# Kernel optimization log

Measured on AMD Instinct MI355X. Metric: run time of the kernel, lower is better.

## Reference

```python
import math
import jax, jax.numpy as jnp
from jax import lax

D_MODEL = 2048
BATCH = 4
SEQ = 2048
DEPTH = 4

N_EVEN = (DEPTH + 1) // 2
N_ODD = DEPTH // 2
BLOCK = 128
ROPE_THETA = 10000.0
NORM_EPS = 1e-6

A_HEAD_DIM = 128
A_HEADS = D_MODEL // 2 // A_HEAD_DIM
A_WIDTH = A_HEADS * A_HEAD_DIM
A_PATTERNS = ((128, 1), (512, 4), (2048, 16))
B_WIDTH = D_MODEL // 2
B_BLOCKS = 8
B_BLOCK_DIM = B_WIDTH // B_BLOCKS
B_CONV = 4
LRU_C = 8.0
EVEN_IN = 3 * A_WIDTH + 2 * B_WIDTH
EVEN_MIX = A_WIDTH + B_WIDTH

C_HEAD_DIM = 64
C_HEADS = D_MODEL // 2 // C_HEAD_DIM
C_KV_HEADS = C_HEADS // 8
C_GROUP = C_HEADS // C_KV_HEADS
C_WIDTH = C_HEADS * C_HEAD_DIM
C_KV_WIDTH = C_KV_HEADS * C_HEAD_DIM
C_WINDOW = 128
D_WIDTH = D_MODEL // 2
D_GROUP_DIM = 16
D_GROUPS = D_WIDTH // D_GROUP_DIM
D_STATE = 64
ODD_IN = C_WIDTH + 2 * C_KV_WIDTH + D_WIDTH
ODD_MIX = C_WIDTH + D_WIDTH

D_FF = ((8 * D_MODEL // 3 + 127) // 128) * 128
FFN_CONV = 3


F32 = jnp.float32


def rmsnorm(x, g):
    x32 = x.astype(F32)
    y = x32 * lax.rsqrt(jnp.mean(x32 * x32, axis=-1, keepdims=True) + NORM_EPS)
    return (y * g.astype(F32)).astype(x.dtype)


def modulate(h, shift, scale):
    return (h.astype(F32) * (1.0 + scale[:, None]) + shift[:, None]).astype(h.dtype)


def rope(x, positions):
    half = x.shape[-1] // 2
    inv = ROPE_THETA ** (-jnp.arange(half, dtype=F32) / half)
    ang = positions.astype(F32)[..., None] * inv
    cos, sin = jnp.cos(ang)[:, :, None, :], jnp.sin(ang)[:, :, None, :]
    x1, x2 = x[..., :half].astype(F32), x[..., half:].astype(F32)
    return jnp.concatenate([x1 * cos - x2 * sin, x2 * cos + x1 * sin], axis=-1)


def causal_dwconv(x, w, b):
    k, s = w.shape[0], x.shape[1]
    xp = jnp.pad(x, ((0, 0), (k - 1, 0), (0, 0)))
    out = b
    for i in range(k):
        out = out + w[i] * xp[:, i:i + s]
    return out


def linear_scan(a, b):
    def combine(l, r):
        al, bl = l
        ar, br = r
        return ar * al, ar * bl + br
    _, h = lax.associative_scan(combine, (a, b), axis=1)
    return h


def banded_window_attention(q, k, v, max_dist):
    n, r, l, dh = q.shape
    blk = min(BLOCK, l)
    nb = l // blk
    pad = -(-max_dist // blk) * blk
    span = pad + blk
    kp = jnp.pad(k.astype(F32), ((0, 0), (pad, 0), (0, 0)))
    vp = jnp.pad(v.astype(F32), ((0, 0), (pad, 0), (0, 0)))
    idx = jnp.arange(nb)[:, None] * blk + jnp.arange(span)[None, :]
    kb, vb = kp[:, idx], vp[:, idx]
    qb = q.astype(F32).reshape(n, r, nb, blk, dh)
    s = jnp.einsum('nrbqd,nbkd->nrbqk', qb, kb) * (dh ** -0.5)
    qi = jnp.arange(blk)[:, None]
    kj = jnp.arange(span)[None, :]
    dist = qi + pad - kj
    kpos = jnp.arange(nb)[:, None, None] * blk + kj[None] - pad
    valid = (dist >= 0) & (dist <= max_dist) & (kpos >= 0)
    s = jnp.where(valid, s, -jnp.inf)
    m = jnp.max(s, axis=-1, keepdims=True)
    p = jnp.exp(s - m)
    den = jnp.sum(p, axis=-1)
    o = jnp.einsum('nrbqk,nbkd->nrbqd', p, vb) / den[..., None]
    lse = m[..., 0] + jnp.log(den)
    return o.reshape(n, r, l, dh), lse.reshape(n, r, l)


def dilated_window_attention(q, k, v):
    b, s, h, dh = q.shape
    outs, lses = [], []
    for window, dil in A_PATTERNS:
        l = s // dil
        def to_sub(t):
            return t.reshape(b, l, dil, h, dh).transpose(0, 2, 3, 1, 4).reshape(b * dil * h, l, dh)
        o, lse = banded_window_attention(to_sub(q)[:, None], to_sub(k), to_sub(v), window // dil)
        outs.append(o.reshape(b, dil, h, l, dh).transpose(0, 3, 1, 2, 4).reshape(b, s, h, dh))
        lses.append(lse.reshape(b, dil, h, l).transpose(0, 3, 1, 2).reshape(b, s, h))
    w = jax.nn.softmax(jnp.stack(lses, axis=0), axis=0)
    return jnp.einsum('pbsh,pbshd->bshd', w, jnp.stack(outs, axis=0))


def rg_lru(xb, conv_w, conv_b, ga_w, ga_b, gx_w, gx_b, lam):
    b, s, _ = xb.shape
    xc = causal_dwconv(xb.astype(F32), conv_w.astype(F32), conv_b.astype(F32))
    xh = xc.reshape(b, s, B_BLOCKS, B_BLOCK_DIM)
    r = jax.nn.sigmoid(jnp.einsum('bshi,hij->bshj', xh, ga_w.astype(F32)).reshape(b, s, B_WIDTH) + ga_b.astype(F32))
    i = jax.nn.sigmoid(jnp.einsum('bshi,hij->bshj', xh, gx_w.astype(F32)).reshape(b, s, B_WIDTH) + gx_b.astype(F32))
    log_a = -LRU_C * r * jax.nn.softplus(-lam.astype(F32))
    a = jnp.exp(log_a)
    mult = jnp.sqrt(-jnp.expm1(2.0 * log_a))
    return linear_scan(a, mult * (i * xc))


def sink_window_attention(q, k, v, sinks):
    b, s, _, dh = q.shape
    qg = q.reshape(b, s, C_KV_HEADS, C_GROUP, dh).transpose(0, 2, 3, 1, 4).reshape(b * C_KV_HEADS, C_GROUP, s, dh)
    kg = k.transpose(0, 2, 1, 3).reshape(b * C_KV_HEADS, s, dh)
    vg = v.transpose(0, 2, 1, 3).reshape(b * C_KV_HEADS, s, dh)
    o, lse = banded_window_attention(qg, kg, vg, C_WINDOW - 1)
    sink = sinks.astype(F32).reshape(1, C_KV_HEADS, C_GROUP, 1)
    keep = jax.nn.sigmoid(lse.reshape(b, C_KV_HEADS, C_GROUP, s) - sink)
    o = o.reshape(b, C_KV_HEADS, C_GROUP, s, dh) * keep[..., None]
    return o.transpose(0, 3, 1, 2, 4).reshape(b, s, C_WIDTH)


def s5_ssm(u, a_re, a_im, b_re, b_im, c_re, c_im, d_skip, log_dt, glu_w, glu_b):
    b, s, _ = u.shape
    u32 = u.astype(F32).reshape(b, s, D_GROUPS, D_GROUP_DIM)
    lam = lax.complex(a_re.astype(F32), a_im.astype(F32))
    dt = jnp.exp(log_dt.astype(F32))[:, None]
    a_bar = jnp.exp(lam * dt)
    b_mat = lax.complex(b_re.astype(F32), b_im.astype(F32))
    b_bar = ((a_bar - 1.0) / lam)[..., None] * b_mat
    bu = jnp.einsum('bsgc,gpc->bsgp', u32.astype(jnp.complex64), b_bar)
    state = linear_scan(jnp.broadcast_to(a_bar, bu.shape), bu)
    c_mat = lax.complex(c_re.astype(F32), c_im.astype(F32))
    y = jnp.einsum('bsgp,gcp->bsgc', state, c_mat).real + d_skip.astype(F32).reshape(D_GROUPS, D_GROUP_DIM) * u32
    z = jax.nn.gelu(y.reshape(b, s, D_WIDTH))
    return z * jax.nn.sigmoid(z @ glu_w.astype(F32) + glu_b.astype(F32))


def even_mixer(h, positions, w_in, conv_w, conv_b, ga_w, ga_b, gx_w, gx_b, lam, w_out):
    b, s, _ = h.shape
    proj = h @ w_in
    q, k, v, xb, yb = jnp.split(proj, [A_WIDTH, 2 * A_WIDTH, 3 * A_WIDTH, 3 * A_WIDTH + B_WIDTH], axis=-1)
    q = rope(q.reshape(b, s, A_HEADS, A_HEAD_DIM), positions)
    k = rope(k.reshape(b, s, A_HEADS, A_HEAD_DIM), positions)
    attn = dilated_window_attention(q, k, v.reshape(b, s, A_HEADS, A_HEAD_DIM)).reshape(b, s, A_WIDTH)
    lru = rg_lru(xb, conv_w, conv_b, ga_w, ga_b, gx_w, gx_b, lam) * jax.nn.gelu(yb.astype(F32))
    return jnp.concatenate([attn, lru], axis=-1).astype(h.dtype) @ w_out


def odd_mixer(h, positions, w_in, sinks, a_re, a_im, b_re, b_im, c_re, c_im, d_skip, log_dt, glu_w, glu_b, w_out):
    b, s, _ = h.shape
    proj = h @ w_in
    q, k, v, u = jnp.split(proj, [C_WIDTH, C_WIDTH + C_KV_WIDTH, C_WIDTH + 2 * C_KV_WIDTH], axis=-1)
    q = rope(q.reshape(b, s, C_HEADS, C_HEAD_DIM), positions)
    k = rope(k.reshape(b, s, C_KV_HEADS, C_HEAD_DIM), positions)
    attn = sink_window_attention(q, k, v.reshape(b, s, C_KV_HEADS, C_HEAD_DIM), sinks)
    ssm = s5_ssm(u, a_re, a_im, b_re, b_im, c_re, c_im, d_skip, log_dt, glu_w, glu_b)
    return jnp.concatenate([attn, ssm], axis=-1).astype(h.dtype) @ w_out


def conv_ffn(h, w_in, conv_w, conv_b, w_out):
    u = causal_dwconv((h @ w_in).astype(F32), conv_w.astype(F32), conv_b.astype(F32))
    g, v = jnp.split(u, 2, axis=-1)
    return (jax.nn.gelu(g) * v).astype(h.dtype) @ w_out


def setup_inputs(seed: int = 0) -> dict:
    key = jax.random.key(seed)
    ks = iter(jax.random.split(key, 48))

    def nrm(shape, scale):
        return scale * jax.random.normal(next(ks), shape, F32)

    def unif(shape, lo, hi):
        return jax.random.uniform(next(ks), shape, F32, lo, hi)

    x = nrm((BATCH, SEQ, D_MODEL), 1.0)
    c = nrm((BATCH, D_MODEL), 1.0)
    positions = (jax.random.randint(next(ks), (BATCH, 1), 0, 1024, dtype=jnp.int32)
                 + jnp.arange(SEQ, dtype=jnp.int32)[None, :])
    gate_offset = jnp.repeat(jnp.array([0.0, 0.0, 1.0, 0.0, 0.0, 1.0], F32), D_MODEL)
    ada_w = nrm((DEPTH, D_MODEL, 6 * D_MODEL), 0.1 * D_MODEL ** -0.5)
    ada_b = nrm((DEPTH, 6 * D_MODEL), 0.02) + gate_offset
    norm_mix = 1.0 + nrm((DEPTH, D_MODEL), 0.05)
    norm_ffn = 1.0 + nrm((DEPTH, D_MODEL), 0.05)
    norm_final = 1.0 + nrm((D_MODEL,), 0.05)

    ev_w_in = nrm((N_EVEN, D_MODEL, EVEN_IN), D_MODEL ** -0.5)
    ev_conv_w = nrm((N_EVEN, B_CONV, B_WIDTH), B_CONV ** -0.5)
    ev_conv_b = nrm((N_EVEN, B_WIDTH), 0.02)
    ev_gate_a_w = nrm((N_EVEN, B_BLOCKS, B_BLOCK_DIM, B_BLOCK_DIM), B_BLOCK_DIM ** -0.5)
    ev_gate_a_b = nrm((N_EVEN, B_WIDTH), 0.02)
    ev_gate_x_w = nrm((N_EVEN, B_BLOCKS, B_BLOCK_DIM, B_BLOCK_DIM), B_BLOCK_DIM ** -0.5)
    ev_gate_x_b = nrm((N_EVEN, B_WIDTH), 0.02)
    a_pow_c = unif((N_EVEN, B_WIDTH), 0.9, 0.999)
    a_base = a_pow_c ** (1.0 / LRU_C)
    ev_lambda = jnp.log(a_base) - jnp.log1p(-a_base)
    ev_w_out = nrm((N_EVEN, EVEN_MIX, D_MODEL), EVEN_MIX ** -0.5)

    od_w_in = nrm((N_ODD, D_MODEL, ODD_IN), D_MODEL ** -0.5)
    od_sinks = 3.0 + nrm((N_ODD, C_HEADS), 1.0)
    od_a_re = -0.5 + nrm((N_ODD, D_GROUPS, D_STATE), 0.01)
    od_a_im = math.pi * jnp.arange(D_STATE, dtype=F32) + nrm((N_ODD, D_GROUPS, D_STATE), 0.01)
    od_b_re = nrm((N_ODD, D_GROUPS, D_STATE, D_GROUP_DIM), (2.0 * D_GROUP_DIM) ** -0.5)
    od_b_im = nrm((N_ODD, D_GROUPS, D_STATE, D_GROUP_DIM), (2.0 * D_GROUP_DIM) ** -0.5)
# ... rest of the reference not shown
```

## Files before the change

### kernel.hip

```cpp
#include <hip/hip_runtime.h>
#include <cstdio>
#include <cstdint>
namespace pg8 {
#define PG8_LAS __attribute__((address_space(3)))
typedef unsigned short bf16_t;
typedef short bf16x8 __attribute__((ext_vector_type(8)));
typedef float f32x4 __attribute__((ext_vector_type(4)));
typedef unsigned u32x4 __attribute__((ext_vector_type(4)));
typedef unsigned u32x2 __attribute__((ext_vector_type(2)));
constexpr int BM = 256, BK = 64, HALF = 128, HTB = HALF * BK * 2  , STAGE_BYTES = 8 * HTB, NXCD = 8, WGM = 8;

__host__ __device__ __forceinline__ int lds_byte(int r, int c) { const int st = (r >> 4) * 2 + (c >> 5), rr = r & 15, cc = c & 31, ob = rr * 64 + cc * 2; return st * 1024 + (ob ^ (((ob >> 9) & 1) << 5)); }
__host__ __device__ __forceinline__ void stage_rc(int b, int& R, int& C) { const int st = b / 1024, sb = b % 1024, swz = sb ^ (((sb >> 9) & 1) << 5); R = (st >> 1) * 16 + swz / 64; C = (st & 1) * 32 + (swz % 64) / 2; }
__host__ __device__ __forceinline__ int perm32(int rho) { const int n = rho >> 4, i = rho & 15; return 8 * (i >> 2) + 4 * n + (i & 3); }

struct Unit { int pm, pn, ro, nar; };
struct Gemm { const bf16_t* A; const bf16_t* Bt; int M, N, K; };

struct StaticOrder {
    int nM, nN, nwg, G, c, nsplit;
    __host__ __device__ __forceinline__ void init(int M, int N, int G_, int c_, int nsplit_ = 0) { nM = M / BM; nN = N / BM; nwg = nM * nN; G = G_; c = c_; nsplit = nsplit_; }
    __host__ __device__ __forceinline__ bool next(int i, Unit& u) const {
        const long L = (long)i * G + c; if (L >= nwg + nsplit) return false;
        int wgid = (int)L; u.ro = 0; u.nar = 0;
// ... 41 lines not shown
    bf16_t* O; int ldc;
    __device__ __forceinline__ void operator()(const f32x4 (&acc)[2][2][4][2], const Unit& u, int wr, int wc, int fr, int fq) const {
        const int row0 = u.pm * BM + u.ro + wr * 64 + fr, col0 = u.pn * BM + wc * 32 + 8 * fq;
#pragma unroll
        for (int ai = 0; ai < 2; ++ai)
#pragma unroll
            for (int m = 0; m < 4; ++m) { if (ai == 1 && u.nar) break; bf16_t* rowp = O + (size_t)(row0 + ai * HALF + m * 16) * ldc + col0;
#pragma unroll
                for (int bj = 0; bj < 2; ++bj) *(u32x4*)(rowp + bj * HALF) = pack8(acc[ai][bj][m][0], acc[ai][bj][m][1]); }
    }
};

struct EpiEvenIn {
    static constexpr bool PERM = true, AFTER_DRAIN = false;
    bf16_t *Q; const float *cosT, *sinT; float qscale; PG8_LAS const unsigned char* ssb; const float* cv; PG8_LAS float* rtab;
    __device__ __forceinline__ void operator()(const f32x4 (&acc)[2][2][4][2], const Unit& u, int wr, int wc, int fr, int fq) const {
        const int row0 = u.pm * BM + u.ro + wr * 64 + fr;
        f32x4 cv4[2][2];
#pragma unroll
        for (int bj = 0; bj < 2; ++bj)
#pragma unroll
            for (int n = 0; n < 2; ++n) cv4[bj][n] = *(const f32x4*)(cv + (size_t)(u.pm >> 3) * 5120 + u.pn * BM + bj * HALF + wc * 32 + 8 * fq + 4 * n);
        build_rtab(ssb, rtab, wr, wc, fr, fq);
        float rr8[2][4];
#pragma unroll
        for (int ai = 0; ai < 2; ++ai)
#pragma unroll
            for (int m = 0; m < 4; ++m) rr8[ai][m] = rtab[u.ro + wr * 64 + ai * HALF + m * 16 + fr];
        if (u.pn < 8) {
            bf16_t* dst = Q + (size_t)(u.pn >> 2) * (8u << 20); const float sc = (u.pn < 4) ? qscale : 1.0f;
            const int head = (u.pn & 3) * 2 + (wc >> 1), i0 = (wc & 1) * 32 + 8 * fq;
#pragma unroll
            for (int ai = 0; ai < 2; ++ai) { if (ai == 1 && u.nar) break;
#pragma unroll
              for (int mh = 0; mh < 2; ++mh) {
                f32x4 cs[2][4];
#pragma unroll
                for (int m2 = 0; m2 < 2; ++m2) { const int m = m2; const size_t tr = (size_t)(row0 + ai * HALF + (2 * mh + m2) * 16) * 64 + i0;
                    cs[m][0] = *(const f32x4*)(cosT + tr); cs[m][1] = *(const f32x4*)(cosT + tr + 4); cs[m][2] = *(const f32x4*)(sinT + tr); cs[m][3] = *(const f32x4*)(sinT + tr + 4); }
#pragma unroll
                for (int m2 = 0; m2 < 2; ++m2) { const int m = 2 * mh + m2; const int row = row0 + ai * HALF + m * 16; const float rrm = rr8[ai][m];
                    const f32x4 c0 = cs[m2][0], c1 = cs[m2][1], s0 = cs[m2][2], s1 = cs[m2][3];
                    const f32x4 a0 = acc[ai][0][m][0] * rrm + cv4[0][0], a1 = acc[ai][0][m][1] * rrm + cv4[0][1], b0 = acc[ai][1][m][0] * rrm + cv4[1][0], b1 = acc[ai][1][m][1] * rrm + cv4[1][1];
                    const f32x4 o10 = (a0 * c0 - b0 * s0) * sc, o11 = (a1 * c1 - b1 * s1) * sc, o20 = (b0 * c0 + a0 * s0) * sc, o21 = (b1 * c1 + a1 * s1) * sc;
                    bf16_t* rp = dst + (size_t)row * 1024 + head * 128 + i0;
                    *(u32x4*)(rp) = pack8(o10, o11); *(u32x4*)(rp + 64) = pack8(o20, o21); } } }
        } else {
            const int sel = (u.pn - 8) >> 2; bf16_t* dst = Q + (size_t)(u.pn >> 2) * (8u << 20); const int col0 = (u.pn & 3) * 256 + wc * 32 + 8 * fq;
#pragma unroll
            for (int ai = 0; ai < 2; ++ai)
#pragma unroll
                for (int m = 0; m < 4; ++m) { if (ai == 1 && u.nar) break; bf16_t* rowp = dst + (size_t)(row0 + ai * HALF + m * 16) * 1024 + col0; const float rrm = rr8[ai][m];
#pragma unroll
                    for (int bj = 0; bj < 2; ++bj) { f32x4 v0 = acc[ai][bj][m][0] * rrm + cv4[bj][0], v1 = acc[ai][bj][m][1] * rrm + cv4[bj][1];
                        if (sel == 2) { v0 = gelu4(v0); v1 = gelu4(v1); }
                        *(u32x4*)(rowp + bj * HALF) = pack8(v0, v1); } }
        }
    }
};

struct EpiOddIn {
    static constexpr bool PERM = true, AFTER_DRAIN = false;
    bf16_t *Q, *K, *V, *U; const float *cosT, *sinT; float qscale; PG8_LAS const unsigned char* ssb; const float* cv; PG8_LAS float* rtab;
    __device__ __forceinline__ void operator()(const f32x4 (&acc)[2][2][4][2], const Unit& u, int wr, int wc, int fr, int fq) const {
        const int row0 = u.pm * BM + u.ro + wr * 64 + fr;
        f32x4 cv4[2][2];
#pragma unroll
        for (int bj = 0; bj < 2; ++bj)
#pragma unroll
            for (int n = 0; n < 2; ++n) cv4[bj][n] = *(const f32x4*)(cv + (size_t)(u.pm >> 3) * 2304 + u.pn * BM + bj * HALF + wc * 32 + 8 * fq + 4 * n);
        build_rtab(ssb, rtab, wr, wc, fr, fq);
        float rr8[2][4];
#pragma unroll
        for (int ai = 0; ai < 2; ++ai)
#pragma unroll
            for (int m = 0; m < 4; ++m) rr8[ai][m] = rtab[u.ro + wr * 64 + ai * HALF + m * 16 + fr];
        if (u.pn < 4 || (u.pn == 4 && wc < 2)) {
            const bool isq = u.pn < 4; const float sc = isq ? qscale : 1.0f;
            bf16_t* dst = isq ? Q + (u.pn * 4 + wc) * 64 : K + wc * 64; const int pitch = isq ? 1024 : 128;
#pragma unroll
            for (int ai = 0; ai < 2; ++ai) { if (ai == 1 && u.nar) break;
#pragma unroll
              for (int mh = 0; mh < 2; ++mh) {
                f32x4 cs[2][4];
#pragma unroll
                for (int m2 = 0; m2 < 2; ++m2) { const int m = m2; const size_t tr = (size_t)(row0 + ai * HALF + (2 * mh + m2) * 16) * 32 + 8 * fq;
                    cs[m][0] = *(const f32x4*)(cosT + tr); cs[m][1] = *(const f32x4*)(cosT + tr + 4); cs[m][2] = *(const f32x4*)(sinT + tr); cs[m][3] = *(const f32x4*)(sinT + tr + 4); }
#pragma unroll
                for (int m2 = 0; m2 < 2; ++m2) { const int m = 2 * mh + m2; const int row = row0 + ai * HALF + m * 16; const float rrm = rr8[ai][m];
                    const f32x4 c0 = cs[m2][0], c1 = cs[m2][1], s0 = cs[m2][2], s1 = cs[m2][3];
                    const f32x4 a0 = acc[ai][0][m][0] * rrm + cv4[0][0], a1 = acc[ai][0][m][1] * rrm + cv4[0][1], b0 = acc[ai][1][m][0] * rrm + cv4[1][0], b1 = acc[ai][1][m][1] * rrm + cv4[1][1];
                    const f32x4 o10 = (a0 * c0 - b0 * s0) * sc, o11 = (a1 * c1 - b1 * s1) * sc, o20 = (b0 * c0 + a0 * s0) * sc, o21 = (b1 * c1 + a1 * s1) * sc;
                    bf16_t* rp = dst + (size_t)row * pitch + 8 * fq;
                    *(u32x4*)(rp) = pack8(o10, o11); *(u32x4*)(rp + 32) = pack8(o20, o21); } } }
        } else if (u.pn == 4) {
#pragma unroll
            for (int ai = 0; ai < 2; ++ai)
#pragma unroll
                for (int m = 0; m < 4; ++m) { if (ai == 1 && u.nar) break; bf16_t* rowp = V + (size_t)(row0 + ai * HALF + m * 16) * 128 + (wc - 2) * 32 + 8 * fq; const float rrm = rr8[ai][m];
#pragma unroll
                    for (int bj = 0; bj < 2; ++bj) *(u32x4*)(rowp + bj * 64) = pack8(acc[ai][bj][m][0] * rrm + cv4[bj][0], acc[ai][bj][m][1] * rrm + cv4[bj][1]); }
        } else {
            const int col0 = (u.pn - 5) * 256 + wc * 32 + 8 * fq;
#pragma unroll
            for (int ai = 0; ai < 2; ++ai)
#pragma unroll
                for (int m = 0; m < 4; ++m) { if (ai == 1 && u.nar) break; bf16_t* rowp = U + ((size_t)(col0 >> 4) * 8192 + (size_t)(row0 + ai * HALF + m * 16)) * 16 + (col0 & 8); const float rrm = rr8[ai][m];
#pragma unroll
                    for (int bj = 0; bj < 2; ++bj) *(u32x4*)(rowp + (size_t)bj * 8 * 8192 * 16) = pack8(acc[ai][bj][m][0] * rrm + cv4[bj][0], acc[ai][bj][m][1] * rrm + cv4[bj][1]); }
        }
    }
};

struct EpiResid {
    static constexpr bool PERM = true, AFTER_DRAIN = false;
    const float* base32; const bf16_t* baseb; bf16_t* outb; float* out32; const float* gate; bf16_t* Hn; const float* gn; const float* scn; float* ssn; PG8_LAS float* xs;
    template <bool F32BASE, int MB>
    __device__ __forceinline__ void rows(const f32x4 (&acc)[2][2][4][2], const Unit& u, int ai, int wc, int fq, int row0, int col0, const f32x4 (&gv)[2][2], const f32x4 (&an)[2][2]) const {
#pragma unroll
        for (int mb = 0; mb < 4 / MB; ++mb) {
            f32x4 b32[F32BASE ? MB : 1][2][2]; u32x4 b16[F32BASE ? 1 : MB][2];
#pragma unroll
            for (int m2 = 0; m2 < MB; ++m2) { const size_t off = (size_t)(row0 + ai * HALF + (MB * mb + m2) * 16) * 2048 + col0;
#pragma unroll
                for (int bj = 0; bj < 2; ++bj) {
                    if constexpr (F32BASE) { b32[m2][bj][0] = *(const f32x4*)(base32 + off + bj * HALF); b32[m2][bj][1] = *(const f32x4*)(base32 + off + bj * HALF + 4); }
                    else b16[m2][bj] = *(const u32x4*)(baseb + off + bj * HALF); } }
            float s2v[MB];
#pragma unroll
            for (int m2 = 0; m2 < MB; ++m2) { const int m = MB * mb + m2; const int row = row0 + ai * HALF + m * 16; const size_t off = (size_t)row * 2048 + col0; float s2 = 0.f;
#pragma unroll
                for (int bj = 0; bj < 2; ++bj) {
                    f32x4 x0, x1;
                    if constexpr (F32BASE) { x0 = b32[m2][bj][0]; x1 = b32[m2][bj][1]; }
                    else { const u32x4 w = b16[m2][bj]; x0 = (f32x4){bf_lo(w.x), bf_hi(w.x), bf_lo(w.y), bf_hi(w.y)}; x1 = (f32x4){bf_lo(w.z), bf_hi(w.z), bf_lo(w.w), bf_hi(w.w)}; }
                    const f32x4 o0 = x0 + gv[bj][0] * acc[ai][bj][m][0], o1 = x1 + gv[bj][1] * acc[ai][bj][m][1];
                    if (out32) { *(f32x4*)(out32 + off + bj * HALF) = o0; *(f32x4*)(out32 + off + bj * HALF + 4) = o1; }
                    else *(u32x4*)(outb + off + bj * HALF) = pack8(o0, o1);
                    if (Hn) { s2 += ((o0[0] * o0[0] + o0[1] * o0[1]) + (o0[2] * o0[2] + o0[3] * o0[3])) + ((o1[0] * o1[0] + o1[1] * o1[1]) + (o1[2] * o1[2] + o1[3] * o1[3]));
                        *(u32x4*)(Hn + off + bj * HALF) = pack8(o0 * an[bj][0], o1 * an[bj][1]); } }
                s2v[m2] = s2;
            }
            if (Hn) {
#pragma unroll
                for (int m2 = 0; m2 < MB; ++m2) { const int row = row0 + ai * HALF + (MB * mb + m2) * 16;
                    auto p16 = __builtin_amdgcn_permlane16_swap(__float_as_uint(s2v[m2]), __float_as_uint(s2v[m2]), false, false); const float q = __uint_as_float(p16[0]) + __uint_as_float(p16[1]);
                    auto p32 = __builtin_amdgcn_permlane32_swap(__float_as_uint(q), __float_as_uint(q), false, false);
                    if (fq == 0) xs[wc * 256 + row - u.pm * BM] = __uint_as_float(p32[0]) + __uint_as_float(p32[1]); }
            }
        }
    }
    __device__ __forceinline__ void operator()(const f32x4 (&acc)[2][2][4][2], const Unit& u, int wr, int wc, int fr, int fq) const {
        const int row0 = u.pm * BM + wr * 64 + fr, col0 = u.pn * BM + wc * 32 + 8 * fq; const float* gp = gate + (size_t)(u.pm >> 3) * 12288 + col0;
        f32x4 gv[2][2], an[2][2];
#pragma unroll
        for (int bj = 0; bj < 2; ++bj)
#pragma unroll
            for (int n = 0; n < 2; ++n) { gv[bj][n] = *(const f32x4*)(gp + bj * HALF + n * 4);
                an[bj][n] = Hn ? *(const f32x4*)(gn + col0 + bj * HALF + n * 4) * (1.0f + *(const f32x4*)(scn + (size_t)(u.pm >> 3) * 12288 + col0 + bj * HALF + n * 4)) : (f32x4){0.f, 0.f, 0.f, 0.f}; }
#pragma unroll
        for (int ai = 0; ai < 2; ++ai) { if (base32) rows<true, 2>(acc, u, ai, wc, fq, row0, col0, gv, an); else rows<false, 4>(acc, u, ai, wc, fq, row0, col0, gv, an); }
        if (Hn) {
            asm volatile("s_waitcnt lgkmcnt(0)" ::: "memory"); __builtin_amdgcn_s_barrier(); asm volatile("" ::: "memory");
            const int t = (wr * 4 + wc) * 64 + fq * 16 + fr;
            if (t < 256) ssn[((size_t)u.pm * BM + t) * 8 + u.pn] = (xs[t] + xs[256 + t]) + (xs[512 + t] + xs[768 + t]);
        }
    }
};

struct EpiGlu {
    static constexpr bool PERM = true, AFTER_DRAIN = false;
    const bf16_t* Z; bf16_t* MIX; const float* gb;
    __device__ __forceinline__ void operator()(const f32x4 (&acc)[2][2][4][2], const Unit& u, int wr, int wc, int fr, int fq) const {
        const int row0 = u.pm * BM + wr * 64 + fr, col0 = u.pn * BM + wc * 32 + 8 * fq;
        f32x4 bv[2][2];
#pragma unroll
        for (int bj = 0; bj < 2; ++bj)
#pragma unroll
            for (int n = 0; n < 2; ++n) bv[bj][n] = *(const f32x4*)(gb + col0 + bj * HALF + 4 * n);
#pragma unroll
        for (int ai = 0; ai < 2; ++ai) {
#pragma unroll
          for (int mh = 0; mh < 1; ++mh) {
            u32x4 zq[4][2];
#pragma unroll
            for (int m2 = 0; m2 < 4; ++m2)
#pragma unroll
                for (int bj = 0; bj < 2; ++bj) zq[m2][bj] = *(const u32x4*)(Z + (size_t)(row0 + ai * HALF + m2 * 16) * 1024 + col0 + bj * HALF);
#pragma unroll
// ... 227 lines not shown
constexpr int EVEN_IN = 5120, ODD_IN = 2304, DFF = 5504, DFF2 = 11008;
constexpr float LOG2E = 1.4426950408889634f;
constexpr float QSCALE_A = 0.08838834764831845f * LOG2E;
constexpr float QSCALE_C = 0.125f * LOG2E;
enum { I_X = 0, I_C, I_POS, I_ADA_W, I_ADA_B, I_NORM_MIX, I_NORM_FFN, I_NORM_FINAL,
       I_EV_W_IN, I_EV_CONV_W, I_EV_CONV_B, I_EV_GA_W, I_EV_GA_B, I_EV_GX_W, I_EV_GX_B, I_EV_LAMBDA, I_EV_W_OUT,
       I_OD_W_IN, I_OD_SINKS, I_OD_A_RE, I_OD_A_IM, I_OD_B_RE, I_OD_B_IM, I_OD_C_RE, I_OD_C_IM, I_OD_D, I_OD_LOG_DT, I_OD_GLU_W, I_OD_GLU_B, I_OD_W_OUT,
       I_FFN_W_IN, I_FFN_CONV_W, I_FFN_CONV_B, I_FFN_W_OUT, N_INPUTS };
constexpr size_t MiB = 1u << 20;
constexpr size_t WS_CTL = 0, CTL_ZERO_BYTES = 65536;
constexpr size_t WS_SS = 516 * MiB;
constexpr size_t WS_CVEC = 524288;
constexpr int CV_EVIN = 0, CV_ODIN = 2 * 4 * 5120, CV_FFIN = CV_ODIN + 2 * 4 * 2304;
constexpr int CV_TOTAL = CV_FFIN + 4 * 4 * 11008;
constexpr size_t WS_CVPART = 526 * MiB;
constexpr size_t WS_MOD = 11 * MiB;
constexpr size_t WS_COSA = 2 * MiB, WS_SINA = 4 * MiB, WS_COSC = 6 * MiB, WS_SINC = 7 * MiB;
constexpr size_t WS_S5T = 8 * MiB;
constexpr size_t WS_WGATE = 10 * MiB;
constexpr size_t WS_W_EVIN = 12 * MiB, WS_W_EVOUT = 52 * MiB, WS_W_ODIN = 68 * MiB, WS_W_ODOUT = 86 * MiB, WS_W_GLU = 102 * MiB, WS_W_FFIN = 106 * MiB, WS_W_FFOUT = 278 * MiB;
constexpr size_t WS_H = 364 * MiB, WS_MIX = 396 * MiB, WS_Q = 428 * MiB, WS_K = 444 * MiB, WS_V = 460 * MiB, WS_XB = 476 * MiB, WS_YB = 492 * MiB;
constexpr size_t WS_XC = 508 * MiB, WS_LA = 540 * MiB, WS_LB = 572 * MiB, WS_UFF = 604 * MiB, WS_ACT = 776 * MiB, WS_END = 862 * MiB;
constexpr size_t WS_HALO_F = 508 * MiB, WS_HALO_L = 512 * MiB;
constexpr size_t WS_HALO_MF = 560 * MiB, WS_HALO_ML = 564 * MiB;
constexpr int SPLIT_EVIN = 128, SPLIT_ODIN = 32, SPLIT_FFIN = 96;
#ifndef TAIL_HEAVY
#define TAIL_HEAVY 0
#endif
#ifndef NARROW_ALL
#define NARROW_ALL 0
#endif
#ifndef CONV_TAILS
#define CONV_TAILS 1
#endif
constexpr size_t WS_XRES = 712 * MiB;
constexpr int CW_BAR = 4096;
constexpr int RING_BYTES = 131072, LDSCTL_OFF = 163584, LDS_BYTES = 163840;

#define GAS __attribute__((address_space(1)))
#define LAS __attribute__((address_space(3)))
typedef unsigned short bf16;
typedef float f32x4 __attribute__((ext_vector_type(4)));
typedef float f32x2 __attribute__((ext_vector_type(2)));
typedef unsigned u32x4 __attribute__((ext_vector_type(4)));
typedef unsigned u32x2 __attribute__((ext_vector_type(2)));
#define LDS_WAIT() asm volatile("s_waitcnt lgkmcnt(0)" ::: "memory")
// ... 798 lines not shown
#ifndef TAIL_INPROJ
#define TAIL_INPROJ 1
#endif
#ifndef SIDE_BY_SIDE
#define SIDE_BY_SIDE 1
#endif
#ifndef PROBE_R
#define PROBE_R 0
#define PROBE_N 2048
#define PROBE_SPLIT 0
#endif
#ifndef NARROW_ALL
#define NARROW_ALL 0
#endif
#define NARROW_L(l) (NARROW_ALL || (l) == NLAYER - 1)
#ifndef TAIL_HEAVY
#define TAIL_HEAVY 0
#endif
#define TH(a, b) (TAIL_HEAVY ? (a) : (b))
#define NA(a, b) (NARROW_ALL ? (a) : (b))
#ifndef NREP_FIX
#define NREP_FIX 1
#endif
#ifndef MK_ONE_LAUNCH
#define MK_ONE_LAUNCH 1
#endif
__global__ void __launch_bounds__(512, 2) fwd(Params P) {
    extern __shared__ __attribute__((aligned(16))) unsigned char lds_raw[];
    LAS unsigned char* lds = (LAS unsigned char*)lds_raw;
    const int kwave = __builtin_amdgcn_readfirstlane((int)threadIdx.x >> 6);
    for (int u = threadIdx.x; u < (LDS_BYTES - LDSCTL_OFF) / 4; u += 512) ((LAS unsigned*)(lds + LDSCTL_OFF))[u] = 0u;
    __syncthreads();
    const KP kp = (KP)__builtin_amdgcn_kernarg_segment_ptr();
    const int ph_lo = kp->lo, ph_hi = kp->hi;
    unsigned* barw = (unsigned*)(kp->ws + WS_CTL) + CW_BAR + kp->li * XCD_BAR_WORDS;
    XcdBarrier bar; bar.bar = barw; bar.x = 0; bar.w0 = 0u; bar.st = nullptr;
    if (ph_hi - ph_lo > 1) bar = xcd_barrier_post(barw, (volatile LAS unsigned*)(lds + LDSCTL_OFF + 64));
    bar.w0 = (kwave == 0) ? 1u : 0u;
    const bool g256 = gridDim.x == 256;
    const bool tails = g256 && CONV_TAILS;
#define RUN(p) (ph_lo <= (p) && (p) < ph_hi)
#define SEAM(p) do { if (RUN(p) && RUN((p) + 1)) for (int rb_ = 0; rb_ < NREP_BAR; ++rb_) xcd_barrier(bar); } while (0)

    if (RUN(0)) for (int rep = 0; rep < NREP_P; ++rep) phase_ada(kp, kwave, lds);
    SEAM(0);
    if (RUN(1)) for (int rep = 0; rep < NREP_P; ++rep) phase_prep(kp, kwave, lds, tails);
// ... 27 lines not shown
                if (SIDE_BY_SIDE && g256 && rep + 1 == NREP_G) {
                    const int ab = blockIdx.x; if (ab >= 128) phase_attn<1>(kp, kwave, lds, e, ab - 128, 128, 384); else phase_attn<1>(kp, kwave, lds, e, 384 + ab, 128, 512); }
                { FRESH_IDS(); if (TAIL_INPROJ && tails && rep + 1 == NREP_G && l == 1 && fbx >= 128) conv_range(kp, lds, 2, NA(8544, 6784), NA(9824, 8064), fbx - 128, 128, fwave, flane); } }
        }
        if (odd) SEAM(pb + 4);
        if (RUN(pb + 6)) for (int rep = 0; rep < NREP_G * NREP_GO; ++rep) { KPREF(P, kp); const int kwave_ = kwave; PHASE_IDS(); const bf16* MIX = (const bf16*)(P.ws + WS_MIX); const float* mod = (const float*)(P.ws + WS_MOD);
            const bf16* W = odd ? (const bf16*)(P.ws + WS_W_ODOUT) + (size_t)e * DM * DM : (const bf16*)(P.ws + WS_W_EVOUT) + (size_t)e * DM * DM;
            pg8::Gemm g{MIX, W, MT, DM, DM}; pg8::StaticOrder S; S.init(MT, DM, G, bx);
            const bool dry = rep + 1 < NREP_G * NREP_GO;
            pg8::EpiResid E{l == 0 ? P.in[I_X] : nullptr, (const bf16*)(P.ws + WS_XRES), dry ? (bf16*)(P.ws + 710 * MiB) : (bf16*)(P.ws + WS_XRES), nullptr, mod + (size_t)l * 4 * 12288 + 2 * DM, dry ? nullptr : (bf16*)(P.ws + WS_H), P.in[I_NORM_FFN] + l * DM, mod + (size_t)l * 4 * 12288 + 4 * DM, (float*)(P.ws + WS_SS) + (size_t)(2 * l + 1) * MT * 8, (LAS float*)(lds + RING_BYTES)};
            pg8::gemm_phase<pg8::EpiResid, pg8::StaticOrder, true, true>(lds, g, S, E, tid);
        }
        SEAM(pb + 6);
        if (RUN(pb + 8)) for (int rep = 0; rep < NREP_G * NREP_GF; ++rep) { KPREF(P, kp); const int kwave_ = kwave; PHASE_IDS(); const bf16* H = (const bf16*)(P.ws + WS_H);
            pg8::Gemm g{H, (const bf16*)(P.ws + WS_W_FFIN) + (size_t)l * DFF2 * DM, MT, DFF2, DM}; pg8::PrefetchOrder S; S.init(MT, DFF2, G, bx, (g256 && NARROW_L(l)) ? SPLIT_FFIN : 0); S.ssp = (const float*)(P.ws + WS_SS) + (size_t)(2 * l + 1) * MT * 8; S.buf = lds + RING_BYTES + 8192; S.wave = wave; S.ui = 0;
            pg8::EpiFfnIn E{(bf16*)(P.ws + WS_ACT), (float*)(P.ws + WS_HALO_F), (float*)(P.ws + WS_HALO_L), (WS_HALO_MF - WS_HALO_F) / 4, P.in[I_FFN_CONV_W] + (size_t)l * 3 * DFF2, P.in[I_FFN_CONV_B] + (size_t)l * DFF2, (LAS float*)(lds + RING_BYTES), lds + RING_BYTES + 8192, (const float*)(P.ws + WS_CVEC) + CV_FFIN + (size_t)l * 4 * DFF2};
#if PROBE_FFN_STORE
            if (rep + 1 < NREP_G * NREP_GF) { pg8::EpiStore E2{(bf16*)(P.ws + WS_UFF), DFF2}; pg8::gemm_phase<pg8::EpiStore, pg8::PrefetchOrder, true, true>(lds, g, S, E2, tid); } else
#endif
            pg8::gemm_phase<pg8::EpiFfnIn, pg8::PrefetchOrder, true, true, true>(lds, g, S, E, tid);
            { FRESH_IDS(); if (tails && rep + 1 == NREP_G * NREP_GF && l + 1 < NLAYER && fbx >= NA(192, 96)) { conv_range(kp, lds, l + 1, NA(conv_total(l + 1) - 2048, l == 1 ? 8064 : TH(4608, 6848)), conv_total(l + 1), fbx - NA(192, 96), NA(64, 160), fwave, flane); if (TAIL_HEAVY && l == 1) conv_range(kp, lds, 3, 0, 2304, fbx - 96, 160, fwave, flane); } }
        }
        SEAM(pb + 8);
        if (RUN(pb + 10)) for (int rep = 0; rep < NREP_G; ++rep) { KPREF(P, kp); const int kwave_ = kwave; PHASE_IDS(); const bf16* ACT = (const bf16*)(P.ws + WS_ACT); const float* mod = (const float*)(P.ws + WS_MOD);
            pg8::Gemm g{ACT, (const bf16*)(P.ws + WS_W_FFOUT) + (size_t)l * DM * DFF, MT, DM, DFF}; pg8::StaticOrder S; S.init(MT, DM, G, bx);
            if (l + 1 < NLAYER && rep == 0) cvec_reduce(kp, l + 1, bx, G, tid);
            for (int rfix = 0; rfix < NREP_FIX; ++rfix) { pg8::Unit fu; int lastpm = -1; for (int i = 0; S.next(i, fu); ++i) if (fu.pm != lastpm) { lastpm = fu.pm;
                ffn_fix_panel((const float*)(P.ws + WS_HALO_F), (const float*)(P.ws + WS_HALO_L), (bf16*)(P.ws + WS_ACT), P.in[I_FFN_CONV_W] + (size_t)l * 3 * DFF2, P.in[I_FFN_CONV_B] + (size_t)l * DFF2, fu.pm, tid);
                if (g256 && NARROW_L(l)) { pg8::StaticOrder T; T.init(MT, DFF2, G, bx, SPLIT_FFIN); ffn_fix_mid((const float*)(P.ws + WS_HALO_MF), (const float*)(P.ws + WS_HALO_ML), (bf16*)(P.ws + WS_ACT), P.in[I_FFN_CONV_W] + (size_t)l * 3 * DFF2, P.in[I_FFN_CONV_B] + (size_t)l * DFF2, T, fu.pm, tid); } }
              asm volatile("s_waitcnt vmcnt(0)" ::: "memory"); __syncthreads(); }
            const bool dry = rep + 1 < NREP_G, last = l == NLAYER - 1;
            pg8::EpiResid E{nullptr, (const bf16*)(P.ws + WS_XRES), dry ? (bf16*)(P.ws + 710 * MiB) : (bf16*)(P.ws + WS_XRES), nullptr, mod + (size_t)l * 4 * 12288 + 5 * DM, (dry || last) ? nullptr : (bf16*)(P.ws + WS_H), P.in[I_NORM_MIX] + (last ? l : l + 1) * DM, mod + (size_t)(last ? l : l + 1) * 4 * 12288 + DM, (float*)(P.ws + WS_SS) + (size_t)(2 * l + 2) * MT * 8, (LAS float*)(lds + RING_BYTES)};
            pg8::gemm_phase<pg8::EpiResid, pg8::StaticOrder, true, true>(lds, g, S, E, tid);
        }
        SEAM(pb + 10);
    }
#if PROBE_R
    for (int rep = 0; rep < PROBE_R; ++rep) { KPREF(P, kp); const int kwave_ = kwave; PHASE_IDS();
        pg8::Gemm g{(const bf16*)(P.ws + WS_H), (const bf16*)(P.ws + WS_W_FFIN), MT, PROBE_N, DM}; pg8::StaticOrder S; S.init(MT, PROBE_N, G, bx, PROBE_SPLIT);
        pg8::EpiStore E{(bf16*)(P.ws + WS_Q), PROBE_N};
        pg8::gemm_phase<pg8::EpiStore, pg8::StaticOrder, true, true, PROBE_SPLIT != 0>(lds, g, S, E, tid); xcd_barrier(bar); }
#endif
    if (RUN(N_PHASES - 1)) phase_final(kp, kwave);
#undef RUN
#undef SEAM
}

extern "C" void kernel_launch(void* const* d_in, const int* in_sizes, int n_in, void* d_out, int out_size, void* d_ws, size_t ws_size, hipStream_t stream) {
    static int grid = 0;
    if (grid == 0) {
        if (n_in != N_INPUTS || out_size != MT * DM || ws_size < WS_END) { fprintf(stderr, "kernel_launch: unexpected shapes: n_in %d out %d ws %zu (need %zu)\n", n_in, out_size, ws_size, (size_t)WS_END); grid = -1; return; }
        int dev = 0, cus = 0, per_cu = 0;
        if (hipGetDevice(&dev) != hipSuccess || hipDeviceGetAttribute(&cus, hipDeviceAttributeMultiprocessorCount, dev) != hipSuccess) { grid = -1; return; }
        if (hipFuncSetAttribute((const void*)fwd, hipFuncAttributeMaxDynamicSharedMemorySize, LDS_BYTES) != hipSuccess) { fprintf(stderr, "kernel_launch: hipFuncSetAttribute failed\n"); grid = -1; return; }
        if (hipOccupancyMaxActiveBlocksPerMultiprocessor(&per_cu, (const void*)fwd, 512, LDS_BYTES) != hipSuccess || per_cu < 1) fprintf(stderr, "kernel_launch: occupancy query says %d\n", per_cu);
        (void)hipGetLastError();
        grid = cus;
    }
    if (grid < 0) return;
    if (hipMemsetAsync((char*)d_ws + WS_CTL, 0, CTL_ZERO_BYTES, stream) != hipSuccess) return;
    Params p{};
    for (int i = 0; i < N_INPUTS; ++i) p.in[i] = (const float*)d_in[i];
    p.out = (float*)d_out; p.ws = (unsigned char*)d_ws; p.pad = 0;
#if MK_ONE_LAUNCH
    p.lo = 0; p.hi = N_PHASES; p.li = 0;
    hipLaunchKernelGGL(fwd, dim3(grid), dim3(512), LDS_BYTES, stream, p);
// ... 7 lines not shown
```

Measured before the change: 3.681 ms.

## Fuse final RMSNorm into last layer's FFN output GEMM epilogue

Adds an EpiFinal epilogue for the last layer's FFN down-projection. It applies the gated residual, computes per-row sum-of-squares partials, and synchronises the 8 column tiles of each row panel through an atomic counter and spin-wait. It then writes the final RMSNorm output directly, which removes the separate phase_final pass and a round-trip of the residual. The epilogues also read row scales from LDS per use instead of caching them in registers, to cut register pressure. In exchange, the cross-workgroup spin-wait risks stalls if tiles of a panel are not co-resident, and the residual gets no bf16 rounding before the norm.

```diff
diff --git a/kernel.hip b/kernel.hip
--- a/kernel.hip
+++ b/kernel.hip
@@ -87,11 +87,6 @@
 #pragma unroll
             for (int n = 0; n < 2; ++n) cv4[bj][n] = *(const f32x4*)(cv + (size_t)(u.pm >> 3) * 5120 + u.pn * BM + bj * HALF + wc * 32 + 8 * fq + 4 * n);
         build_rtab(ssb, rtab, wr, wc, fr, fq);
-        float rr8[2][4];
-#pragma unroll
-        for (int ai = 0; ai < 2; ++ai)
-#pragma unroll
-            for (int m = 0; m < 4; ++m) rr8[ai][m] = rtab[u.ro + wr * 64 + ai * HALF + m * 16 + fr];
         if (u.pn < 8) {
             bf16_t* dst = Q + (size_t)(u.pn >> 2) * (8u << 20); const float sc = (u.pn < 4) ? qscale : 1.0f;
             const int head = (u.pn & 3) * 2 + (wc >> 1), i0 = (wc & 1) * 32 + 8 * fq;
@@ -104,7 +99,7 @@
                 for (int m2 = 0; m2 < 2; ++m2) { const int m = m2; const size_t tr = (size_t)(row0 + ai * HALF + (2 * mh + m2) * 16) * 64 + i0;
                     cs[m][0] = *(const f32x4*)(cosT + tr); cs[m][1] = *(const f32x4*)(cosT + tr + 4); cs[m][2] = *(const f32x4*)(sinT + tr); cs[m][3] = *(const f32x4*)(sinT + tr + 4); }
 #pragma unroll
-                for (int m2 = 0; m2 < 2; ++m2) { const int m = 2 * mh + m2; const int row = row0 + ai * HALF + m * 16; const float rrm = rr8[ai][m];
+                for (int m2 = 0; m2 < 2; ++m2) { const int m = 2 * mh + m2; const int row = row0 + ai * HALF + m * 16; const float rrm = rtab[u.ro + wr * 64 + ai * HALF + m * 16 + fr];
                     const f32x4 c0 = cs[m2][0], c1 = cs[m2][1], s0 = cs[m2][2], s1 = cs[m2][3];
                     const f32x4 a0 = acc[ai][0][m][0] * rrm + cv4[0][0], a1 = acc[ai][0][m][1] * rrm + cv4[0][1], b0 = acc[ai][1][m][0] * rrm + cv4[1][0], b1 = acc[ai][1][m][1] * rrm + cv4[1][1];
                     const f32x4 o10 = (a0 * c0 - b0 * s0) * sc, o11 = (a1 * c1 - b1 * s1) * sc, o20 = (b0 * c0 + a0 * s0) * sc, o21 = (b1 * c1 + a1 * s1) * sc;
@@ -115,7 +110,7 @@
 #pragma unroll
             for (int ai = 0; ai < 2; ++ai)
 #pragma unroll
-                for (int m = 0; m < 4; ++m) { if (ai == 1 && u.nar) break; bf16_t* rowp = dst + (size_t)(row0 + ai * HALF + m * 16) * 1024 + col0; const float rrm = rr8[ai][m];
+                for (int m = 0; m < 4; ++m) { if (ai == 1 && u.nar) break; bf16_t* rowp = dst + (size_t)(row0 + ai * HALF + m * 16) * 1024 + col0; const float rrm = rtab[u.ro + wr * 64 + ai * HALF + m * 16 + fr];
 #pragma unroll
                     for (int bj = 0; bj < 2; ++bj) { f32x4 v0 = acc[ai][bj][m][0] * rrm + cv4[bj][0], v1 = acc[ai][bj][m][1] * rrm + cv4[bj][1];
                         if (sel == 2) { v0 = gelu4(v0); v1 = gelu4(v1); }
@@ -135,11 +130,6 @@
 #pragma unroll
             for (int n = 0; n < 2; ++n) cv4[bj][n] = *(const f32x4*)(cv + (size_t)(u.pm >> 3) * 2304 + u.pn * BM + bj * HALF + wc * 32 + 8 * fq + 4 * n);
         build_rtab(ssb, rtab, wr, wc, fr, fq);
-        float rr8[2][4];
-#pragma unroll
-        for (int ai = 0; ai < 2; ++ai)
-#pragma unroll
-            for (int m = 0; m < 4; ++m) rr8[ai][m] = rtab[u.ro + wr * 64 + ai * HALF + m * 16 + fr];
         if (u.pn < 4 || (u.pn == 4 && wc < 2)) {
             const bool isq = u.pn < 4; const float sc = isq ? qscale : 1.0f;
             bf16_t* dst = isq ? Q + (u.pn * 4 + wc) * 64 : K + wc * 64; const int pitch = isq ? 1024 : 128;
@@ -152,7 +142,7 @@
                 for (int m2 = 0; m2 < 2; ++m2) { const int m = m2; const size_t tr = (size_t)(row0 + ai * HALF + (2 * mh + m2) * 16) * 32 + 8 * fq;
                     cs[m][0] = *(const f32x4*)(cosT + tr); cs[m][1] = *(const f32x4*)(cosT + tr + 4); cs[m][2] = *(const f32x4*)(sinT + tr); cs[m][3] = *(const f32x4*)(sinT + tr + 4); }
 #pragma unroll
-                for (int m2 = 0; m2 < 2; ++m2) { const int m = 2 * mh + m2; const int row = row0 + ai * HALF + m * 16; const float rrm = rr8[ai][m];
+                for (int m2 = 0; m2 < 2; ++m2) { const int m = 2 * mh + m2; const int row = row0 + ai * HALF + m * 16; const float rrm = rtab[u.ro + wr * 64 + ai * HALF + m * 16 + fr];
                     const f32x4 c0 = cs[m2][0], c1 = cs[m2][1], s0 = cs[m2][2], s1 = cs[m2][3];
                     const f32x4 a0 = acc[ai][0][m][0] * rrm + cv4[0][0], a1 = acc[ai][0][m][1] * rrm + cv4[0][1], b0 = acc[ai][1][m][0] * rrm + cv4[1][0], b1 = acc[ai][1][m][1] * rrm + cv4[1][1];
                     const f32x4 o10 = (a0 * c0 - b0 * s0) * sc, o11 = (a1 * c1 - b1 * s1) * sc, o20 = (b0 * c0 + a0 * s0) * sc, o21 = (b1 * c1 + a1 * s1) * sc;
@@ -162,7 +152,7 @@
 #pragma unroll
             for (int ai = 0; ai < 2; ++ai)
 #pragma unroll
-                for (int m = 0; m < 4; ++m) { if (ai == 1 && u.nar) break; bf16_t* rowp = V + (size_t)(row0 + ai * HALF + m * 16) * 128 + (wc - 2) * 32 + 8 * fq; const float rrm = rr8[ai][m];
+                for (int m = 0; m < 4; ++m) { if (ai == 1 && u.nar) break; bf16_t* rowp = V + (size_t)(row0 + ai * HALF + m * 16) * 128 + (wc - 2) * 32 + 8 * fq; const float rrm = rtab[u.ro + wr * 64 + ai * HALF + m * 16 + fr];
 #pragma unroll
                     for (int bj = 0; bj < 2; ++bj) *(u32x4*)(rowp + bj * 64) = pack8(acc[ai][bj][m][0] * rrm + cv4[bj][0], acc[ai][bj][m][1] * rrm + cv4[bj][1]); }
         } else {
@@ -170,7 +160,7 @@
 #pragma unroll
             for (int ai = 0; ai < 2; ++ai)
 #pragma unroll
-                for (int m = 0; m < 4; ++m) { if (ai == 1 && u.nar) break; bf16_t* rowp = U + ((size_t)(col0 >> 4) * 8192 + (size_t)(row0 + ai * HALF + m * 16)) * 16 + (col0 & 8); const float rrm = rr8[ai][m];
+                for (int m = 0; m < 4; ++m) { if (ai == 1 && u.nar) break; bf16_t* rowp = U + ((size_t)(col0 >> 4) * 8192 + (size_t)(row0 + ai * HALF + m * 16)) * 16 + (col0 & 8); const float rrm = rtab[u.ro + wr * 64 + ai * HALF + m * 16 + fr];
 #pragma unroll
                     for (int bj = 0; bj < 2; ++bj) *(u32x4*)(rowp + (size_t)bj * 8 * 8192 * 16) = pack8(acc[ai][bj][m][0] * rrm + cv4[bj][0], acc[ai][bj][m][1] * rrm + cv4[bj][1]); }
         }
@@ -216,6 +206,7 @@
         }
     }
     __device__ __forceinline__ void operator()(const f32x4 (&acc)[2][2][4][2], const Unit& u, int wr, int wc, int fr, int fq) const {
+        asm volatile("" : "+v"(fr), "+v"(fq));
         const int row0 = u.pm * BM + wr * 64 + fr, col0 = u.pn * BM + wc * 32 + 8 * fq; const float* gp = gate + (size_t)(u.pm >> 3) * 12288 + col0;
         f32x4 gv[2][2], an[2][2];
 #pragma unroll
@@ -230,6 +221,59 @@
             const int t = (wr * 4 + wc) * 64 + fq * 16 + fr;
             if (t < 256) ssn[((size_t)u.pm * BM + t) * 8 + u.pn] = (xs[t] + xs[256 + t]) + (xs[512 + t] + xs[768 + t]);
         }
+    }
+};
+
+struct EpiFinal {
+    static constexpr bool PERM = true, AFTER_DRAIN = false;
+    const bf16_t* baseb; const float* gate; const float* gfin; float* fin; float* fpart; unsigned* fcnt; PG8_LAS float* xs; PG8_LAS float* rt;
+    template <int MODE>
+    __device__ __forceinline__ void rows(const f32x4 (&acc)[2][2][4][2], const Unit& u, int ai, int wc, int fq, int row0, int col0, const f32x4 (&gv)[2][2], const f32x4 (&gf)[2][2]) const {
+        u32x4 b16[4][2];
+#pragma unroll
+        for (int m = 0; m < 4; ++m)
+#pragma unroll
+            for (int bj = 0; bj < 2; ++bj) b16[m][bj] = *(const u32x4*)(baseb + (size_t)(row0 + ai * HALF + m * 16) * 2048 + col0 + bj * HALF);
+        float s2v[4];
+#pragma unroll
+        for (int m = 0; m < 4; ++m) { const int row = row0 + ai * HALF + m * 16; const size_t off = (size_t)row * 2048 + col0; float s2 = 0.f; const float r = MODE == 2 ? rt[row - u.pm * BM] : 0.f;
+#pragma unroll
+            for (int bj = 0; bj < 2; ++bj) { const u32x4 w = b16[m][bj];
+                const f32x4 x0 = (f32x4){bf_lo(w.x), bf_hi(w.x), bf_lo(w.y), bf_hi(w.y)}, x1 = (f32x4){bf_lo(w.z), bf_hi(w.z), bf_lo(w.w), bf_hi(w.w)};
+                const f32x4 o0 = x0 + gv[bj][0] * acc[ai][bj][m][0], o1 = x1 + gv[bj][1] * acc[ai][bj][m][1];
+                if (MODE == 1) s2 += ((o0[0] * o0[0] + o0[1] * o0[1]) + (o0[2] * o0[2] + o0[3] * o0[3])) + ((o1[0] * o1[0] + o1[1] * o1[1]) + (o1[2] * o1[2] + o1[3] * o1[3]));
+                else { *(f32x4*)(fin + off + bj * HALF) = o0 * r * gf[bj][0]; *(f32x4*)(fin + off + bj * HALF + 4) = o1 * r * gf[bj][1]; } }
+            s2v[m] = s2; }
+        if (MODE == 1) {
+#pragma unroll
+            for (int m = 0; m < 4; ++m) { const int row = row0 + ai * HALF + m * 16;
+                auto p16 = __builtin_amdgcn_permlane16_swap(__float_as_uint(s2v[m]), __float_as_uint(s2v[m]), false, false); const float q = __uint_as_float(p16[0]) + __uint_as_float(p16[1]);
+                auto p32 = __builtin_amdgcn_permlane32_swap(__float_as_uint(q), __float_as_uint(q), false, false);
+                if (fq == 0) xs[wc * 256 + row - u.pm * BM] = __uint_as_float(p32[0]) + __uint_as_float(p32[1]); } }
+    }
+    __device__ __forceinline__ void operator()(const f32x4 (&acc)[2][2][4][2], const Unit& u, int wr, int wc, int fr, int fq) const {
+        asm volatile("" : "+v"(fr), "+v"(fq));
+        const int row0 = u.pm * BM + wr * 64 + fr, col0 = u.pn * BM + wc * 32 + 8 * fq; const float* gp = gate + (size_t)(u.pm >> 3) * 12288 + col0;
+        f32x4 gv[2][2], gf[2][2];
+#pragma unroll
+        for (int bj = 0; bj < 2; ++bj)
+#pragma unroll
+            for (int n = 0; n < 2; ++n) { gv[bj][n] = *(const f32x4*)(gp + bj * HALF + n * 4); gf[bj][n] = *(const f32x4*)(gfin + col0 + bj * HALF + n * 4); }
+#pragma unroll
+        for (int ai = 0; ai < 2; ++ai) rows<1>(acc, u, ai, wc, fq, row0, col0, gv, gf);
+        asm volatile("s_waitcnt lgkmcnt(0)" ::: "memory"); __builtin_amdgcn_s_barrier(); asm volatile("" ::: "memory");
+        const int t = (wr * 4 + wc) * 64 + fq * 16 + fr;
+        if (t < 256) __hip_atomic_store((unsigned*)(fpart + ((size_t)u.pm * BM + t) * 8 + u.pn), __float_as_uint((xs[t] + xs[256 + t]) + (xs[512 + t] + xs[768 + t])), __ATOMIC_RELAXED, __HIP_MEMORY_SCOPE_AGENT);
+        asm volatile("s_waitcnt vmcnt(0)" ::: "memory"); __builtin_amdgcn_s_barrier(); asm volatile("" ::: "memory");
+        if (t == 0) (void)__hip_atomic_fetch_add(fcnt + u.pm * 16, 1u, __ATOMIC_RELAXED, __HIP_MEMORY_SCOPE_AGENT);
+        if (wr == 0 && wc == 0) { unsigned sp = 0; while (__hip_atomic_load(fcnt + u.pm * 16, __ATOMIC_RELAXED, __HIP_MEMORY_SCOPE_AGENT) < 8u && ++sp < (1u << 22)) __builtin_amdgcn_s_sleep(1);
+            __builtin_amdgcn_fence(__ATOMIC_ACQUIRE, "agent"); asm volatile("s_waitcnt vmcnt(0)" ::: "memory"); }
+        __builtin_amdgcn_s_barrier(); asm volatile("" ::: "memory");
+        if (t < 256) { const float* pp = fpart + ((size_t)u.pm * BM + t) * 8; const f32x4 pa = *(const f32x4*)pp, pb = *(const f32x4*)(pp + 4);
+            rt[t] = rsqrtf((((pa[0] + pa[1]) + (pa[2] + pa[3])) + ((pb[0] + pb[1]) + (pb[2] + pb[3]))) * (1.0f / 2048.0f) + 1e-6f); }
+        asm volatile("s_waitcnt lgkmcnt(0)" ::: "memory"); __builtin_amdgcn_s_barrier(); asm volatile("" ::: "memory");
+#pragma unroll
+        for (int ai = 0; ai < 2; ++ai) rows<2>(acc, u, ai, wc, fq, row0, col0, gv, gf);
     }
 };
 
@@ -503,6 +547,8 @@
 constexpr size_t WS_H = 364 * MiB, WS_MIX = 396 * MiB, WS_Q = 428 * MiB, WS_K = 444 * MiB, WS_V = 460 * MiB, WS_XB = 476 * MiB, WS_YB = 492 * MiB;
 constexpr size_t WS_XC = 508 * MiB, WS_LA = 540 * MiB, WS_LB = 572 * MiB, WS_UFF = 604 * MiB, WS_ACT = 776 * MiB, WS_END = 862 * MiB;
 constexpr size_t WS_HALO_F = 508 * MiB, WS_HALO_L = 512 * MiB;
+constexpr size_t WS_FPART = 590 * MiB;
+constexpr int CW_FIN = 14336;
 constexpr size_t WS_HALO_MF = 560 * MiB, WS_HALO_ML = 564 * MiB;
 constexpr int SPLIT_EVIN = 128, SPLIT_ODIN = 32, SPLIT_FFIN = 96;
 #ifndef TAIL_HEAVY
@@ -1347,6 +1393,9 @@
 #ifndef NREP_FIX
 #define NREP_FIX 1
 #endif
+#ifndef FUSE_FINAL
+#define FUSE_FINAL 1
+#endif
 #ifndef MK_ONE_LAUNCH
 #define MK_ONE_LAUNCH 1
 #endif
@@ -1420,6 +1469,15 @@
             { FRESH_IDS(); if (tails && rep + 1 == NREP_G * NREP_GF && l + 1 < NLAYER && fbx >= NA(192, 96)) { conv_range(kp, lds, l + 1, NA(conv_total(l + 1) - 2048, l == 1 ? 8064 : TH(4608, 6848)), conv_total(l + 1), fbx - NA(192, 96), NA(64, 160), fwave, flane); if (TAIL_HEAVY && l == 1) conv_range(kp, lds, 3, 0, 2304, fbx - 96, 160, fwave, flane); } }
         }
         SEAM(pb + 8);
+        if (RUN(pb + 10) && l == NLAYER - 1 && g256 && FUSE_FINAL) { KPREF(P, kp); const int kwave_ = kwave; PHASE_IDS(); const bf16* ACT = (const bf16*)(P.ws + WS_ACT); const float* mod = (const float*)(P.ws + WS_MOD);
+            pg8::Gemm g{ACT, (const bf16*)(P.ws + WS_W_FFOUT) + (size_t)l * DM * DFF, MT, DM, DFF}; pg8::StaticOrder S; S.init(MT, DM, G, bx);
+            { pg8::Unit fu; int lastpm = -1; for (int i = 0; S.next(i, fu); ++i) if (fu.pm != lastpm) { lastpm = fu.pm;
+                ffn_fix_panel((const float*)(P.ws + WS_HALO_F), (const float*)(P.ws + WS_HALO_L), (bf16*)(P.ws + WS_ACT), P.in[I_FFN_CONV_W] + (size_t)l * 3 * DFF2, P.in[I_FFN_CONV_B] + (size_t)l * DFF2, fu.pm, tid);
+                if (NARROW_L(l)) { pg8::StaticOrder T; T.init(MT, DFF2, G, bx, SPLIT_FFIN); ffn_fix_mid((const float*)(P.ws + WS_HALO_MF), (const float*)(P.ws + WS_HALO_ML), (bf16*)(P.ws + WS_ACT), P.in[I_FFN_CONV_W] + (size_t)l * 3 * DFF2, P.in[I_FFN_CONV_B] + (size_t)l * DFF2, T, fu.pm, tid); } }
+              asm volatile("s_waitcnt vmcnt(0)" ::: "memory"); __syncthreads(); }
+            pg8::EpiFinal EF{(const bf16*)(P.ws + WS_XRES), mod + (size_t)l * 4 * 12288 + 5 * DM, P.in[I_NORM_FINAL], P.out, (float*)(P.ws + WS_FPART), (unsigned*)(P.ws + WS_CTL) + CW_FIN, (LAS float*)(lds + RING_BYTES), (LAS float*)(lds + RING_BYTES + 6144)};
+            pg8::gemm_phase<pg8::EpiFinal, pg8::StaticOrder, true, true>(lds, g, S, EF, tid);
+        } else
         if (RUN(pb + 10)) for (int rep = 0; rep < NREP_G; ++rep) { KPREF(P, kp); const int kwave_ = kwave; PHASE_IDS(); const bf16* ACT = (const bf16*)(P.ws + WS_ACT); const float* mod = (const float*)(P.ws + WS_MOD);
             pg8::Gemm g{ACT, (const bf16*)(P.ws + WS_W_FFOUT) + (size_t)l * DM * DFF, MT, DM, DFF}; pg8::StaticOrder S; S.init(MT, DM, G, bx);
             if (l + 1 < NLAYER && rep == 0) cvec_reduce(kp, l + 1, bx, G, tid);
@@ -1439,7 +1497,7 @@
         pg8::EpiStore E{(bf16*)(P.ws + WS_Q), PROBE_N};
         pg8::gemm_phase<pg8::EpiStore, pg8::StaticOrder, true, true, PROBE_SPLIT != 0>(lds, g, S, E, tid); xcd_barrier(bar); }
 #endif
-    if (RUN(N_PHASES - 1)) phase_final(kp, kwave);
+    if (RUN(N_PHASES - 1) && !(g256 && FUSE_FINAL)) phase_final(kp, kwave);
 #undef RUN
 #undef SEAM
 }
```

New measurement: 3.659 ms, median of 2. Within noise of the previous version (-0.6%).
